# Performance work log

Hardware: AMD Instinct MI355X
Metric: run time of the kernel (lower is better)

The kernel has to match this reference:

```python
"""Bidirectional hybrid encoder trunk: DEPTH post-norm (DeepNorm) layers.

Each layer: one combined input projection whose columns are split into three
parallel head groups (short gated convolution, multi-scale centred pooling,
2-D Fourier mixing), each group RMS-normalised, concatenated and sent through
one output projection; then x <- LN(alpha*x + mix). Channel mixer: gated MLP
with a centred depthwise width-3 convolution on the gate branch before GELU;
x <- LN(alpha*x + ffn).

Input  x: (BATCH, SEQ, D_MODEL) float32
Output  : (BATCH, SEQ, D_MODEL)
"""
import jax, jax.numpy as jnp
from jax import lax

D_MODEL = 2048
BATCH = 8
SEQ = 4096
DEPTH = 2

HEAD_DIM = 128
D_MIX = D_MODEL
CONV_WIDTH = D_MIX // 2
POOL_WIDTH = D_MIX // 4
FOURIER_WIDTH = D_MIX // 4
POOL_WINDOWS = (2, 4, 8, 16)
POOL_GROUP = POOL_WIDTH // len(POOL_WINDOWS)
FOURIER_HEADS = FOURIER_WIDTH // HEAD_DIM
IN_COLS = 3 * CONV_WIDTH + POOL_WIDTH + FOURIER_WIDTH
D_FF = ((8 * D_MODEL // 3 + 255) // 256) * 256
ALPHA = (2.0 * DEPTH) ** 0.25
BETA = (8.0 * DEPTH) ** -0.25
LN_EPS = 1e-5
RMS_EPS = 1e-6


def layer_norm(x, g, b):
    xf = x.astype(jnp.float32)
    mu = jnp.mean(xf, axis=-1, keepdims=True)
    var = jnp.mean(jnp.square(xf - mu), axis=-1, keepdims=True)
    return ((xf - mu) * lax.rsqrt(var + LN_EPS)).astype(x.dtype) * g + b


def rms_norm(x, g):
    xf = x.astype(jnp.float32)
    ms = jnp.mean(jnp.square(xf), axis=-1, keepdims=True)
    return (xf * lax.rsqrt(ms + RMS_EPS)).astype(x.dtype) * g


def dwconv3_centred(h, w, b=None):
    hp = jnp.pad(h, ((0, 0), (1, 1), (0, 0)))
    y = hp[:, :-2] * w[0] + hp[:, 1:-1] * w[1] + hp[:, 2:] * w[2]
    return y if b is None else y + b


def multiscale_pool(h):
    bsz, s, c = h.shape
    hf = h.astype(jnp.float32)
    cs = jnp.concatenate([jnp.zeros((bsz, 1, c), jnp.float32), lax.cumsum(hf, axis=1)], axis=1)
    pos = jnp.arange(s)
    outs = []
    for gi, w in enumerate(POOL_WINDOWS):
        half = w // 2
        cg = cs[:, :, gi * POOL_GROUP:(gi + 1) * POOL_GROUP]
        hi = jnp.pad(cg[:, half:], ((0, 0), (0, half), (0, 0)), mode="edge")[:, :s]
        lo = jnp.pad(cg[:, :s - half], ((0, 0), (half, 0), (0, 0)))
        count = (jnp.minimum(pos + half, s) - jnp.maximum(pos - half, 0)).astype(jnp.float32)[None, :, None]
        outs.append((hi - lo) / count)
    pooled = jnp.concatenate(outs, axis=-1)
    return (pooled - hf).astype(h.dtype)


def fourier_mix(h):
    bsz, s, _ = h.shape
    hf = h.astype(jnp.float32).reshape(bsz, s, FOURIER_HEADS, HEAD_DIM)
    f = jnp.fft.fftn(hf, axes=(1, 3), norm="ortho").real
    return f.astype(h.dtype)


def setup_inputs(seed: int = 0) -> dict:
    key = jax.random.key(seed)
    ks = jax.random.split(key, 24)
    f32 = jnp.float32
    nrm = lambda k, shape, scale: jax.random.normal(k, shape, f32) * scale
    gain = lambda k, shape: 1.0 + 0.05 * jax.random.normal(k, shape, f32)
    bias = lambda k, shape: 0.02 * jax.random.normal(k, shape, f32)
    return {
        "x": jax.random.normal(ks[0], (BATCH, SEQ, D_MODEL), f32),
        "ln_in_g": gain(ks[1], (D_MODEL,)),
        "ln_in_b": bias(ks[2], (D_MODEL,)),
        "w_in": nrm(ks[3], (DEPTH, D_MODEL, IN_COLS), D_MODEL ** -0.5),
        "conv_a": nrm(ks[4], (DEPTH, 3, CONV_WIDTH), 3.0 ** -0.5),
        "pool_w": nrm(ks[5], (DEPTH, len(POOL_WINDOWS), POOL_GROUP, POOL_GROUP), POOL_GROUP ** -0.5),
        "pool_scale": gain(ks[6], (DEPTH, POOL_WIDTH)),
        "fourier_w": nrm(ks[7], (DEPTH, FOURIER_HEADS, HEAD_DIM, HEAD_DIM), HEAD_DIM ** -0.5),
        "mix_norm_g": gain(ks[8], (DEPTH, D_MIX)),
        "w_out": nrm(ks[9], (DEPTH, D_MIX, D_MODEL), BETA * D_MIX ** -0.5),
        "ln1_g": gain(ks[10], (DEPTH, D_MODEL)),
        "ln1_b": bias(ks[11], (DEPTH, D_MODEL)),
        "w_gate": nrm(ks[12], (DEPTH, D_MODEL, D_FF), D_MODEL ** -0.5),
        "w_up": nrm(ks[13], (DEPTH, D_MODEL, D_FF), D_MODEL ** -0.5),
        "ffn_conv_w": nrm(ks[14], (DEPTH, 3, D_FF), 3.0 ** -0.5),
        "ffn_conv_b": bias(ks[15], (DEPTH, D_FF)),
        "w_down": nrm(ks[16], (DEPTH, D_FF, D_MODEL), BETA * D_FF ** -0.5),
        "ln2_g": gain(ks[17], (DEPTH, D_MODEL)),
        "ln2_b": bias(ks[18], (DEPTH, D_MODEL)),
    }


def reference(x, ln_in_g, ln_in_b, w_in, conv_a, pool_w, pool_scale, fourier_w, mix_norm_g,
              w_out, ln1_g, ln1_b, w_gate, w_up, ffn_conv_w, ffn_conv_b, w_down, ln2_g, ln2_b):
    bsz, s, _ = x.shape
    x = layer_norm(x, ln_in_g, ln_in_b)
    c0, c1, c2 = CONV_WIDTH, 2 * CONV_WIDTH, 3 * CONV_WIDTH
    c3 = c2 + POOL_WIDTH
    for l in range(DEPTH):
        z = jnp.einsum("bsd,dc->bsc", x, w_in[l])
        gate_b, gate_c, v = z[..., :c0], z[..., c0:c1], z[..., c1:c2]
        y_a = gate_b * dwconv3_centred(gate_c * v, conv_a[l])
        pdiff = multiscale_pool(z[..., c2:c3]).reshape(bsz, s, len(POOL_WINDOWS), POOL_GROUP)
        y_b = jnp.einsum("bsgc,gcd->bsgd", pdiff, pool_w[l]).reshape(bsz, s, POOL_WIDTH) * pool_scale[l]
        fr = fourier_mix(z[..., c3:])
        y_c = jnp.einsum("bshc,hcd->bshd", fr, fourier_w[l]).reshape(bsz, s, FOURIER_WIDTH)
        g = mix_norm_g[l]
        mixed = jnp.concatenate([
            rms_norm(y_a, g[:c0]),
            rms_norm(y_b, g[c0:c0 + POOL_WIDTH]),
            rms_norm(y_c, g[c0 + POOL_WIDTH:]),
        ], axis=-1)
        mix_out = jnp.einsum("bsc,cd->bsd", mixed, w_out[l])
        x = layer_norm(ALPHA * x + mix_out, ln1_g[l], ln1_b[l])
        hg = dwconv3_centred(jnp.einsum("bsd,df->bsf", x, w_gate[l]), ffn_conv_w[l], ffn_conv_b[l])
        hu = jnp.einsum("bsd,df->bsf", x, w_up[l])
        ffn_out = jnp.einsum("bsf,fd->bsd", jax.nn.gelu(hg, approximate=False) * hu, w_down[l])
        x = layer_norm(ALPHA * x + ffn_out, ln2_g[l], ln2_b[l])
    return x
```

## Files before the change

### kernel.hip

```cpp
#include <hip/hip_runtime.h>
#include <hip/hip_cooperative_groups.h>
#include <cstdio>
#include <cstdint>
namespace cg = cooperative_groups;

#define LAS __attribute__((address_space(3)))
typedef unsigned short bf16_t;
typedef short bf16x8 __attribute__((ext_vector_type(8)));
typedef short s16x4 __attribute__((ext_vector_type(4)));
typedef float f32x4 __attribute__((ext_vector_type(4)));
typedef float f32x2 __attribute__((ext_vector_type(2)));
typedef unsigned u32x4 __attribute__((ext_vector_type(4)));
typedef unsigned u32x2 __attribute__((ext_vector_type(2)));

constexpr int D = 2048, BATCH = 8, SEQ = 4096, DEPTH = 2, M = BATCH * SEQ;
constexpr int NZ = 4608;
constexpr int ZC_GB = 0, ZC_GC = 1024, ZC_V = 2048, ZC_POOL = 3072, ZC_FR = 3584, ZC_FI = 4096;
constexpr int DFF = 5632, NGU = 2 * DFF;
constexpr float ALPHA = 1.4142135623730951f;
constexpr float LN_EPS = 1e-5f, RMS_EPS = 1e-6f;

constexpr size_t MiB = 1u << 20;
constexpr size_t WS_WIN = 0;
constexpr size_t WS_WO = 36 * MiB;
constexpr size_t WS_WGU = 52 * MiB;
constexpr size_t WS_WD = 140 * MiB;
constexpr size_t WS_PW = 184 * MiB;
constexpr size_t WS_XB = 185 * MiB;
constexpr size_t WS_BIG = 313 * MiB;
constexpr size_t WS_Z = WS_BIG;
constexpr size_t WS_MIX = WS_BIG + 288 * MiB;
constexpr size_t WS_YP = WS_BIG + 416 * MiB;
constexpr size_t WS_EDGE = WS_BIG + 480 * MiB;
constexpr size_t EDGE_ELEMS = (size_t)128 * 2 * 5632;
constexpr size_t WS_END = WS_EDGE + 18 * MiB;

#ifndef PHMASK
#define PHMASK 0xFFFF
#endif
#define PH(n) ((PHMASK >> (n)) & 1)
constexpr int LDS_BYTES = 155648;

__device__ __forceinline__ unsigned cvt_pk_bf16(float lo, float hi) { unsigned r; asm volatile("v_cvt_pk_bf16_f32 %0, %1, %2" : "=v"(r) : "v"(lo), "v"(hi)); return r; }
__device__ __forceinline__ bf16_t f2bf(float x) { return (bf16_t)(cvt_pk_bf16(x, 0.f) & 0xffffu); }
__device__ __forceinline__ float bf_lo(unsigned w) { return __uint_as_float(w << 16); }
__device__ __forceinline__ float bf_hi(unsigned w) { return __uint_as_float(w & 0xffff0000u); }
__device__ __forceinline__ float bf2f(bf16_t b) { return __uint_as_float(((unsigned)b) << 16); }
__device__ __forceinline__ void unpack8(const u32x4 w, float (&f)[8]) {
    f[0] = bf_lo(w.x); f[1] = bf_hi(w.x); f[2] = bf_lo(w.y); f[3] = bf_hi(w.y); f[4] = bf_lo(w.z); f[5] = bf_hi(w.z); f[6] = bf_lo(w.w); f[7] = bf_hi(w.w);
}
__device__ __forceinline__ int launder(int x) { asm volatile("" : "+v"(x)); return x; }
__device__ __forceinline__ float wave_sum(float v) {
#pragma unroll
    for (int o = 1; o < 64; o <<= 1) v += __shfl_xor(v, o);
    return v;
}

namespace pg8 {
constexpr int BM = 256, BK = 64, HALF = 128, HTB = HALF * BK * 2, STAGE_BYTES = 8 * HTB, NXCD = 8, WGM = 8;
__host__ __device__ __forceinline__ int lds_byte(int r, int c) { const int st = (r >> 4) * 2 + (c >> 5), rr = r & 15, cc = c & 31, ob = rr * 64 + cc * 2; return st * 1024 + (ob ^ (((ob >> 9) & 1) << 5)); }
__host__ __device__ __forceinline__ void stage_rc(int b, int& R, int& C) { const int st = b / 1024, sb = b % 1024, swz = sb ^ (((sb >> 9) & 1) << 5); R = (st >> 1) * 16 + swz / 64; C = (st & 1) * 32 + (swz % 64) / 2; }
__host__ __device__ __forceinline__ int perm32(int rho) { const int n = rho >> 4, i = rho & 15; return 8 * (i >> 2) + 4 * n + (i & 3); }

struct Unit { int pm, pn; };
struct Gemm { const bf16_t* A; const bf16_t* Bt; int M, N, K, lda; };

struct StaticOrder {
    int nM, nN, nwg, G, c;
    __device__ void init(int M_, int N_, int G_, int c_) { nM = M_ / BM; nN = N_ / BM; nwg = nM * nN; G = G_; c = c_; }
    __device__ bool next(int i, Unit& u) const {
        const long L = (long)i * G + c; if (L >= nwg) return false;
        int wgid = (int)L; { const int q = nwg / NXCD, r = nwg % NXCD, xcd = wgid % NXCD, off = wgid / NXCD; wgid = (xcd < r ? xcd * (q + 1) : r * (q + 1) + (xcd - r) * q) + off; }
        const int nig = WGM * nN, gid = wgid / nig, fm = gid * WGM, gsz = (nM - fm) < WGM ? (nM - fm) : WGM;
        u.pm = fm + ((wgid % nig) % gsz); u.pn = (wgid % nig) / gsz; return true;
    }
};

struct EpiBf16 {
    static constexpr bool PERM = true;
    bf16_t* O; int ldc;
    __device__ __forceinline__ void operator()(const f32x4 (&acc)[2][2][4][2], const Unit& u, int wr, int wc, int fr, int fq) const {
        const int row0 = u.pm * BM + wr * 64 + fr; const int col0 = u.pn * BM + wc * 32 + 8 * fq;
#pragma unroll
        for (int ai = 0; ai < 2; ++ai)
#pragma unroll
            for (int m = 0; m < 4; ++m) { bf16_t* rowp = O + (size_t)(row0 + ai * HALF + m * 16) * ldc + col0;
#pragma unroll
                for (int bj = 0; bj < 2; ++bj) { const f32x4 v0 = acc[ai][bj][m][0], v1 = acc[ai][bj][m][1];
                    u32x4 w; w.x = cvt_pk_bf16(v0[0], v0[1]); w.y = cvt_pk_bf16(v0[2], v0[3]); w.z = cvt_pk_bf16(v1[0], v1[1]); w.w = cvt_pk_bf16(v1[2], v1[3]);
                    *(u32x4*)(rowp + bj * HALF) = w; } }
    }
};
struct EpiRes {
    static constexpr bool PERM = false;
    float* X; int ldc; float alpha;
    __device__ __forceinline__ void operator()(const f32x4 (&acc)[2][2][4][2], const Unit& u, int wr, int wc, int fr, int fq) const {
        const int row0 = u.pm * BM + wr * 64 + fr, col0 = u.pn * BM + wc * 32 + 4 * fq;
#pragma unroll
        for (int ai = 0; ai < 2; ++ai)
#pragma unroll
            for (int m = 0; m < 4; ++m) { float* rowp = X + (size_t)(row0 + ai * HALF + m * 16) * ldc + col0;
#pragma unroll
                for (int bj = 0; bj < 2; ++bj)
#pragma unroll
                    for (int n = 0; n < 2; ++n) { f32x4* p = (f32x4*)(rowp + bj * HALF + n * 16); const f32x4 xv = *p; *p = xv * alpha + acc[ai][bj][m][n]; }
                asm volatile("" ::: "memory"); }
    }
};

__device__ __forceinline__ f32x2 gelu_pk(f32x2 v) {
    const f32x2 av = __builtin_elementwise_abs(v), d = av * 0.2316418882f + 1.0f;
    f32x2 t; t.x = __builtin_amdgcn_rcpf(d.x); t.y = __builtin_amdgcn_rcpf(d.y);
    f32x2 q = t * 0.5307027145f + (-0.7265760135f); q = q * t + 0.7107068705f; q = q * t + (-0.142248368f); q = q * t + 0.127414796f; q = q * t;
    const f32x2 s = (v * v) * (-0.72134752044f);
    f32x2 e; e.x = __builtin_amdgcn_exp2f(s.x); e.y = __builtin_amdgcn_exp2f(s.y);
    const f32x2 m = v * (q * e), r = v - m;
    f32x2 o; o.x = v.x < 0.f ? m.x : r.x; o.y = v.y < 0.f ? m.y : r.y; return o;
}
__device__ __forceinline__ f32x4 gelu4(f32x4 v) { const f32x2 a = gelu_pk((f32x2){v.x, v.y}), b = gelu_pk((f32x2){v.z, v.w}); return (f32x4){a.x, a.y, b.x, b.y}; }
__device__ __forceinline__ float dpp_ror1(float x) { return __builtin_bit_cast(float, __builtin_amdgcn_update_dpp(0, __builtin_bit_cast(int, x), 0x121, 0xf, 0xf, false)); }
__device__ __forceinline__ float dpp_rol1(float x) { return __builtin_bit_cast(float, __builtin_amdgcn_update_dpp(0, __builtin_bit_cast(int, x), 0x12F, 0xf, 0xf, false)); }
__device__ __forceinline__ f32x4 ror4(f32x4 v) { return (f32x4){dpp_ror1(v.x), dpp_ror1(v.y), dpp_ror1(v.z), dpp_ror1(v.w)}; }
__device__ __forceinline__ f32x4 rol4(f32x4 v) { return (f32x4){dpp_rol1(v.x), dpp_rol1(v.y), dpp_rol1(v.z), dpp_rol1(v.w)}; }
__device__ __forceinline__ f32x4 sel4(bool c, f32x4 a, f32x4 b) { return (f32x4){c ? a.x : b.x, c ? a.y : b.y, c ? a.z : b.z, c ? a.w : b.w}; }

struct EpiGU {
    static constexpr bool PERM = true;
    bf16_t* H; int ldh; const float* cw; const float* cb; int dff; float* EG; float* EP; float* EU; LAS float* halo;
    __device__ __forceinline__ void operator()(const f32x4 (&acc)[2][2][4][2], const Unit& u, int wr, int wc, int fr, int fq) const {
        const int fl = wc * 32 + 8 * fq, f0 = u.pn * HALF + fl;
#pragma unroll
        for (int ai = 0; ai < 2; ++ai) { LAS float* hp = halo + ((ai * 2 + wr) * 2) * 128 + fl;
            if (fr == 0) { *(LAS f32x4*)(hp) = acc[ai][0][0][0]; *(LAS f32x4*)(hp + 4) = acc[ai][0][0][1]; }
            if (fr == 15) { *(LAS f32x4*)(hp + 128) = acc[ai][0][3][0]; *(LAS f32x4*)(hp + 132) = acc[ai][0][3][1]; } }
        asm volatile("s_waitcnt lgkmcnt(0)" ::: "memory"); __builtin_amdgcn_s_barrier(); asm volatile("" ::: "memory");
        const f32x4 zero4 = (f32x4){0.f, 0.f, 0.f, 0.f};
#pragma unroll
        for (int n = 0; n < 2; ++n) {
            const f32x4 w0 = *(const f32x4*)(cw + f0 + 4 * n), w1 = *(const f32x4*)(cw + dff + f0 + 4 * n), w2 = *(const f32x4*)(cw + 2 * dff + f0 + 4 * n), bb = *(const f32x4*)(cb + f0 + 4 * n);
#pragma unroll
            for (int ai = 0; ai < 2; ++ai) {
                const int idx = ai * 2 + wr;
                const f32x4 hprev = (idx > 0) ? *(const LAS f32x4*)(halo + ((idx - 1) * 2 + 1) * 128 + fl + 4 * n) : zero4;
                const f32x4 hnext = (idx < 3) ? *(const LAS f32x4*)(halo + ((idx + 1) * 2) * 128 + fl + 4 * n) : zero4;
                f32x4 rr[4], rl[4];
#pragma unroll
                for (int m = 0; m < 4; ++m) { rr[m] = ror4(acc[ai][0][m][n]); rl[m] = rol4(acc[ai][0][m][n]); }
#pragma unroll
                for (int m = 0; m < 4; ++m) {
                    const f32x4 pv = sel4(fr == 0, m > 0 ? rr[m > 0 ? m - 1 : 0] : hprev, rr[m]);
                    const f32x4 nx = sel4(fr == 15, m < 3 ? rl[m < 3 ? m + 1 : 3] : hnext, rl[m]);
                    const f32x4 y = w0 * pv + w1 * acc[ai][0][m][n] + w2 * nx + bb;
                    if (ai == 0 && m == 0) { if (wr == 0 && fr == 0) { const size_t eo = ((size_t)u.pm * 2 + 0) * dff + f0 + 4 * n; *(f32x4*)(EG + eo) = acc[0][0][0][n]; *(f32x4*)(EP + eo) = y; *(f32x4*)(EU + eo) = acc[0][1][0][n]; } }
                    if (ai == 1 && m == 3) { if (wr == 1 && fr == 15) { const size_t eo = ((size_t)u.pm * 2 + 1) * dff + f0 + 4 * n; *(f32x4*)(EG + eo) = acc[1][0][3][n]; *(f32x4*)(EP + eo) = y; *(f32x4*)(EU + eo) = acc[1][1][3][n]; } }
                    const f32x4 o = gelu4(y) * acc[ai][1][m][n];
                    u32x2 w; w.x = cvt_pk_bf16(o.x, o.y); w.y = cvt_pk_bf16(o.z, o.w);
                    *(u32x2*)(H + (size_t)(u.pm * BM + ai * HALF + wr * 64 + m * 16 + fr) * ldh + f0 + 4 * n) = w;
                }
            }
        }
    }
};

template <class Epi, bool ALIGN_EPI>
__device__ __forceinline__ void gemm_phase(LAS unsigned char* lds, const Gemm g, const StaticOrder& S, const Epi& E) {
    const int tid = launder(threadIdx.x), wid = __builtin_amdgcn_readfirstlane(tid >> 6), lane = tid & 63, wr = wid >> 2, wc = wid & 3, fr = lane & 15, fq = lane >> 4;
    const int K = g.K, nt = K / BK, lda = g.lda;
    unsigned voffA[2], voffB[2];
#pragma unroll
    for (int i = 0; i < 2; ++i) { int R, C; stage_rc(tid * 16 + i * 8192, R, C); const int Rb = Epi::PERM ? ((R & ~31) + perm32(R & 31)) : R;
        voffA[i] = (unsigned)(R * lda + C) * 2u; voffB[i] = (unsigned)(Rb * K + C) * 2u; }
    const size_t kstep = (size_t)(BK * 2);
    const size_t hstepA = (size_t)HALF * lda * 2, hstepB = (size_t)HALF * K * 2;
    const size_t tstepA = 2 * hstepA, tstepB = 2 * hstepB;
    const unsigned ldsw = (unsigned)wid * 1024u;
    const int aoff = lds_byte(wr * 64 + fr, fq * 8), boff = lds_byte(wc * 32 + fr, fq * 8);
#define PG8_SA(b, h) (((b) * 2 + (h)) * HTB)
#define PG8_SB(b, h) ((4 + (b) * 2 + (h)) * HTB)
#define PG8_STAGE(bufoff, gbase, voff) do { _Pragma("unroll") for (int _i = 0; _i < 2; ++_i) \
        __builtin_amdgcn_global_load_lds((const unsigned*)((const char*)(gbase) + (voff)[_i]), (LAS unsigned*)(lds + (bufoff) + ldsw + _i * 8192), 16, 0, 0); } while (0)
#define PG8_LDA(dst, b, h) do { _Pragma("unroll") for (int m = 0; m < 4; ++m) _Pragma("unroll") for (int k = 0; k < 2; ++k) dst[m][k] = *(const LAS bf16x8*)(lds + PG8_SA(b, h) + aoff + m * 2048 + k * 1024); } while (0)
#define PG8_LDB(dst, b, h) do { _Pragma("unroll") for (int n = 0; n < 2; ++n) _Pragma("unroll") for (int k = 0; k < 2; ++k) dst[n][k] = *(const LAS bf16x8*)(lds + PG8_SB(b, h) + boff + n * 2048 + k * 1024); } while (0)
#define PG8_MMA(ai, bj, At, Bt) do { __builtin_amdgcn_s_setprio(1); _Pragma("unroll") for (int m = 0; m < 4; ++m) _Pragma("unroll") for (int n = 0; n < 2; ++n) _Pragma("unroll") for (int k = 0; k < 2; ++k) \
        acc[ai][bj][m][n] = __builtin_amdgcn_mfma_f32_16x16x32_bf16(Bt[n][k], At[m][k], acc[ai][bj][m][n], 0, 0, 0); __builtin_amdgcn_s_setprio(0); } while (0)
#define PG8_WAIT_V(n) asm volatile("s_waitcnt vmcnt(" #n ")" ::: "memory")
#define PG8_WAIT_L(n) asm volatile("s_waitcnt lgkmcnt(" #n ")" ::: "memory")
#define PG8_BAR __builtin_amdgcn_s_barrier()
#define PG8_SCHED __builtin_amdgcn_sched_barrier(0)
    Unit cur, nxt; int ui = 0;
    if (!S.next(0, cur)) return;
    f32x4 acc[2][2][4][2];
#pragma unroll
    for (int a = 0; a < 2; ++a)
#pragma unroll
        for (int b = 0; b < 2; ++b)
#pragma unroll
            for (int m = 0; m < 4; ++m)
#pragma unroll
                for (int n = 0; n < 2; ++n) acc[a][b][m][n] = (f32x4){0.f, 0.f, 0.f, 0.f};
    bf16x8 At[4][2], B0[2][2], B1[2][2];
    const char* cA = (const char*)g.A + (size_t)cur.pm * tstepA; const char* cB = (const char*)g.Bt + (size_t)cur.pn * tstepB;
    PG8_STAGE(PG8_SB(0, 0), cB, voffB); PG8_STAGE(PG8_SB(0, 1), cB + hstepB, voffB); PG8_STAGE(PG8_SA(0, 0), cA, voffA); PG8_STAGE(PG8_SA(0, 1), cA + hstepA, voffA);
    if (wr == 1) PG8_BAR;
    PG8_WAIT_V(2); PG8_BAR;
    PG8_STAGE(PG8_SB(1, 0), cB + kstep, voffB); PG8_STAGE(PG8_SA(1, 0), cA + kstep, voffA); PG8_STAGE(PG8_SB(1, 1), cB + hstepB + kstep, voffB);
    PG8_WAIT_V(6); PG8_BAR;
    for (;;) {
        const bool has_next = S.next(ui + 1, nxt);
        const char* nA = has_next ? (const char*)g.A + (size_t)nxt.pm * tstepA : cA; const char* nB = has_next ? (const char*)g.Bt + (size_t)nxt.pn * tstepB : cB;
        for (int t = 0; t < nt; t += 2) {
            const bool last = (t == nt - 2);
            const char* a1 = cA + (size_t)(t + 1) * kstep;
            const char* a2 = last ? nA : cA + (size_t)(t + 2) * kstep; const char* b2 = last ? nB : cB + (size_t)(t + 2) * kstep;
            const char* a3 = a2 + kstep; const char* b3 = b2 + kstep;
            PG8_LDB(B0, 0, 0); PG8_LDB(B1, 0, 1); PG8_SCHED; PG8_LDA(At, 0, 0); PG8_STAGE(PG8_SA(1, 1), a1 + hstepA, voffA);
            PG8_WAIT_V(8); PG8_WAIT_L(0); PG8_BAR; PG8_MMA(0, 0, At, B0); PG8_MMA(0, 1, At, B1); PG8_BAR; PG8_SCHED;
            PG8_LDA(At, 0, 1); PG8_STAGE(PG8_SB(0, 0), b2, voffB); PG8_STAGE(PG8_SB(0, 1), b2 + hstepB, voffB); PG8_STAGE(PG8_SA(0, 0), a2, voffA);
            PG8_WAIT_V(8); PG8_WAIT_L(0); PG8_BAR; PG8_MMA(1, 0, At, B0); PG8_MMA(1, 1, At, B1); PG8_BAR; PG8_SCHED;
            PG8_LDB(B0, 1, 0); PG8_LDB(B1, 1, 1); PG8_SCHED; PG8_LDA(At, 1, 0); PG8_STAGE(PG8_SA(0, 1), a2 + hstepA, voffA);
            PG8_WAIT_V(8); PG8_WAIT_L(0); PG8_BAR; PG8_MMA(0, 0, At, B0); PG8_MMA(0, 1, At, B1); PG8_BAR; PG8_SCHED;
            PG8_LDA(At, 1, 1); PG8_STAGE(PG8_SB(1, 0), b3, voffB); PG8_STAGE(PG8_SB(1, 1), b3 + hstepB, voffB); PG8_STAGE(PG8_SA(1, 0), a3, voffA);
            PG8_WAIT_V(8); PG8_WAIT_L(0); PG8_BAR; PG8_MMA(1, 0, At, B0); PG8_MMA(1, 1, At, B1); PG8_BAR; PG8_SCHED;
        }
        if constexpr (ALIGN_EPI) { if (wr == 0) PG8_BAR; }
        E(acc, cur, wr, wc, fr, fq);
        if (!has_next) break;
#pragma unroll
        for (int a = 0; a < 2; ++a)
#pragma unroll
            for (int b = 0; b < 2; ++b)
#pragma unroll
                for (int m = 0; m < 4; ++m)
#pragma unroll
                    for (int n = 0; n < 2; ++n) acc[a][b][m][n] = (f32x4){0.f, 0.f, 0.f, 0.f};
        cur = nxt; cA = nA; cB = nB; ++ui;
        if constexpr (ALIGN_EPI) { if (wr == 1) PG8_BAR; }
    }
    PG8_WAIT_V(0);
    if constexpr (!ALIGN_EPI) { if (wr == 0) PG8_BAR; }
    PG8_BAR;
#undef PG8_SA
#undef PG8_SB
#undef PG8_STAGE
#undef PG8_LDA
#undef PG8_LDB
#undef PG8_MMA
#undef PG8_WAIT_V
#undef PG8_WAIT_L
#undef PG8_BAR
#undef PG8_SCHED
}
}

struct Args { const float* in[19]; float* out; unsigned char* ws; };

#define LDS_WAIT() asm volatile("s_waitcnt lgkmcnt(0)" ::: "memory")

__device__ __forceinline__ void p0_transpose_item(const float* W, int K, int pitch, int nblk, bf16_t* WT, int row_off, LAS float* scr, int item, int lane, int il = 0) {
    const int kb = item / nblk, nb = item % nblk, k0 = 64 * kb, n0 = 32 * nb;
    const int rbase = il ? ((n0 >> 7) * 256 + (n0 & 127) + (il == 2 ? 128 : 0)) : row_off + n0;
#pragma unroll 8
    for (int i = 0; i < 32; ++i) { const int kk = 2 * i + (lane >> 5); scr[kk * 33 + (lane & 31)] = W[(size_t)(k0 + kk) * pitch + n0 + (lane & 31)]; }
    LDS_WAIT(); asm volatile("" ::: "memory");
    const int c = lane & 7;
#pragma unroll
    for (int j = 0; j < 4; ++j) { const int n = (lane >> 3) + 8 * j; const LAS float* s = scr + (8 * c) * 33 + n;
        u32x4 o; o.x = cvt_pk_bf16(s[0 * 33], s[1 * 33]); o.y = cvt_pk_bf16(s[2 * 33], s[3 * 33]); o.z = cvt_pk_bf16(s[4 * 33], s[5 * 33]); o.w = cvt_pk_bf16(s[6 * 33], s[7 * 33]);
        *(u32x4*)(WT + (size_t)(rbase + n) * K + k0 + 8 * c) = o; }
    LDS_WAIT(); asm volatile("" ::: "memory");
}

template <int MODE>
__device__ __forceinline__ void ln_row(const float* xrow, const bf16_t* xbrow, const bf16_t* yrow, const float* g, const float* b, float* of, bf16_t* ob, int lane) {
    f32x4 v[8]; float s = 0.f;
    if (MODE == 1) {
        const u32x2* xr = (const u32x2*)xbrow + lane; const u32x2* yr = (const u32x2*)yrow + lane; u32x2 xv[8], yv[8];
#pragma unroll
        for (int j = 0; j < 8; ++j) { xv[j] = xr[64 * j]; yv[j] = yr[64 * j]; }
#pragma unroll
        for (int j = 0; j < 8; ++j) { v[j] = (f32x4){bf_lo(xv[j].x), bf_hi(xv[j].x), bf_lo(xv[j].y), bf_hi(xv[j].y)} * ALPHA + (f32x4){bf_lo(yv[j].x), bf_hi(yv[j].x), bf_lo(yv[j].y), bf_hi(yv[j].y)}; s += (v[j].x + v[j].y) + (v[j].z + v[j].w); }
    } else {
        const f32x4* xr = (const f32x4*)xrow + lane;
#pragma unroll
        for (int j = 0; j < 8; ++j) { v[j] = xr[64 * j]; s += (v[j].x + v[j].y) + (v[j].z + v[j].w); }
    }
    const float mean = wave_sum(s) * (1.f / D); float s2 = 0.f;
#pragma unroll
    for (int j = 0; j < 8; ++j) { v[j] = v[j] - mean; s2 += (v[j].x * v[j].x + v[j].y * v[j].y) + (v[j].z * v[j].z + v[j].w * v[j].w); }
    const float rstd = 1.f / sqrtf(wave_sum(s2) * (1.f / D) + LN_EPS);
    const f32x4* gp = (const f32x4*)g + lane; const f32x4* bp = (const f32x4*)b + lane;
#pragma unroll
    for (int j = 0; j < 8; ++j) { const f32x4 o = v[j] * rstd * gp[64 * j] + bp[64 * j];
        if (of) ((f32x4*)of + lane)[64 * j] = o;
        if (ob) { u32x2 w; w.x = cvt_pk_bf16(o.x, o.y); w.y = cvt_pk_bf16(o.z, o.w); ((u32x2*)ob + lane)[64 * j] = w; } }
}

__global__ void __launch_bounds__(512, 2) fwd_kernel(Args args) {
    extern __shared__ __attribute__((aligned(16))) unsigned char lds_raw[];
    LAS unsigned char* lds = (LAS unsigned char*)lds_raw;
    cg::grid_group grid = cg::this_grid();
    const int tid0 = threadIdx.x, wave = __builtin_amdgcn_readfirstlane(tid0 >> 6);
    const int G = gridDim.x, bid = blockIdx.x;
    const int gw = bid * 8 + wave, NGW = G * 8;
    unsigned char* ws = args.ws;
    float* X = args.out;
    bf16_t* XB = (bf16_t*)(ws + WS_XB);
    bf16_t* Z = (bf16_t*)(ws + WS_Z);
    bf16_t* MIX = (bf16_t*)(ws + WS_MIX);
    bf16_t* YP = (bf16_t*)(ws + WS_YP);
    bf16_t* HB = (bf16_t*)(ws + WS_BIG);
    bf16_t* Y2 = (bf16_t*)(ws + WS_BIG + 352 * MiB);
    float* EDG = (float*)(ws + WS_EDGE);
    bf16_t* PWT = (bf16_t*)(ws + WS_PW);
    bf16_t* Y1 = (bf16_t*)(ws + WS_Z);

    if (PH(0)) {
        const int tid = launder(tid0), lane = tid & 63;
        for (int it = bid; it < 256; it += G) {
            const int l = it >> 7, h = (it >> 5) & 3, cs = (it >> 4) & 1, kc = it & 15;
            LAS float* CW = (LAS float*)lds;
            {
                const int c = tid >> 2, d0 = (tid & 3) * 32;
                float a[32];
#pragma unroll
                for (int j = 0; j < 32; ++j) a[j] = 0.f;
                const float* Wf = args.in[7] + ((size_t)(l * 4 + h) * 128) * 128 + d0;
                for (int cp = 0; cp < 128; ++cp) {
                    const float fr_ = (float)((c * cp) & 127) * (1.f / 128.f);
                    const float tw = cs ? -__builtin_amdgcn_sinf(fr_) : __builtin_amdgcn_cosf(fr_);
                    const f32x4* wr_ = (const f32x4*)(Wf + (size_t)cp * 128);
#pragma unroll
                    for (int j = 0; j < 8; ++j) { const f32x4 w = wr_[j]; a[4 * j] += tw * w.x; a[4 * j + 1] += tw * w.y; a[4 * j + 2] += tw * w.z; a[4 * j + 3] += tw * w.w; }
                }
#pragma unroll
                for (int j = 0; j < 32; ++j) CW[c * 128 + d0 + j] = a[j] * 0.08838834764831845f;
            }
            __syncthreads();
            {
                const int k = kc * 128 + (tid & 127), d0 = (tid >> 7) * 32;
                float a[32];
#pragma unroll
                for (int j = 0; j < 32; ++j) a[j] = 0.f;
                const float* wrow = args.in[3] + ((size_t)l * D + k) * 4096 + 3584 + h * 128;
                for (int c4 = 0; c4 < 32; ++c4) {
                    const f32x4 wv = *(const f32x4*)(wrow + 4 * c4);
#pragma unroll
                    for (int cc = 0; cc < 4; ++cc) { const float av = wv[cc]; const LAS f32x4* cwp = (const LAS f32x4*)(CW + (4 * c4 + cc) * 128 + d0);
#pragma unroll
                        for (int j = 0; j < 8; ++j) { const f32x4 w = cwp[j]; a[4 * j] += av * w.x; a[4 * j + 1] += av * w.y; a[4 * j + 2] += av * w.z; a[4 * j + 3] += av * w.w; } }
                }
                bf16_t* dst = (bf16_t*)(ws + WS_WIN) + ((size_t)l * NZ + ZC_FR + cs * 512 + h * 128 + d0) * D + k;
#pragma unroll
                for (int j = 0; j < 32; ++j) dst[(size_t)j * D] = f2bf(a[j]);
            }
            __syncthreads();
        }
        {
            LAS float* scr = (LAS float*)(lds + wave * 16384);
            constexpr int I_IN = 32 * 112, I_O = 32 * 64, I_G = 32 * 176, I_D = 88 * 64, I_L = I_IN + I_O + 2 * I_G + I_D;
            for (int it = gw; it < 2 * I_L; it += NGW) {
                const int l = it / I_L; int r = it - l * I_L;
                if (r < I_IN) { p0_transpose_item(args.in[3] + (size_t)l * D * 4096, D, 4096, 112, (bf16_t*)(ws + WS_WIN) + (size_t)l * NZ * D, 0, scr, r, lane); continue; } r -= I_IN;
                if (r < I_O) { p0_transpose_item(args.in[9] + (size_t)l * D * D, D, D, 64, (bf16_t*)(ws + WS_WO) + (size_t)l * D * D, 0, scr, r, lane); continue; } r -= I_O;
                if (r < I_G) { p0_transpose_item(args.in[12] + (size_t)l * D * DFF, D, DFF, 176, (bf16_t*)(ws + WS_WGU) + (size_t)l * NGU * D, 0, scr, r, lane, 1); continue; } r -= I_G;
                if (r < I_G) { p0_transpose_item(args.in[13] + (size_t)l * D * DFF, D, DFF, 176, (bf16_t*)(ws + WS_WGU) + (size_t)l * NGU * D, DFF, scr, r, lane, 2); continue; } r -= I_G;
                p0_transpose_item(args.in[16] + (size_t)l * DFF * D, DFF, D, 64, (bf16_t*)(ws + WS_WD) + (size_t)l * D * DFF, 0, scr, r, lane);
            }
        }
        for (int i = bid * 512 + tid; i < 2 * 4 * 128 * 128; i += G * 512) { const int c = i & 127, d = (i >> 7) & 127, lg = i >> 14; PWT[i] = f2bf(args.in[5][((size_t)lg * 128 + c) * 128 + d]); }
        for (int m = gw; m < M; m += NGW) ln_row<0>(args.in[0] + (size_t)m * D, nullptr, nullptr, args.in[1], args.in[2], nullptr, XB + (size_t)m * D, lane);
    }
    grid.sync();

    for (int l = 0; l < DEPTH; ++l) {
        if (PH(1)) {
            pg8::Gemm g{XB, (const bf16_t*)(ws + WS_WIN) + (size_t)l * NZ * D, M, NZ, D, D}; pg8::StaticOrder S; S.init(M, NZ, G, bid);
            pg8::EpiBf16 E{Z, NZ};
            pg8::gemm_phase<pg8::EpiBf16, true>(lds, g, S, E);
        }
        grid.sync();
        if (PH(2)) {
            const int tid = launder(tid0), lane = tid & 63;
            const float* gmix = args.in[8] + (size_t)l * D;
            LAS unsigned char* M1p = lds;
            LAS unsigned char* tile = lds + 128 * 272;
            for (int i = tid; i < 128 * 128; i += 512) {
                const int o = i >> 7, ks_ = (i >> 5) & 3, kq = (i >> 3) & 3, e = (i >> 2) & 1, q = i & 3;
                const int ro = o >> 6, k1 = o & 63, ri = ks_ >> 1, t1 = (ks_ & 1) * 32 + 16 * e + 4 * kq + q;
                const float fr_ = (float)((k1 * t1) & 63) * (1.f / 64.f);
                const float c = __builtin_amdgcn_cosf(fr_) * 0.125f, s = __builtin_amdgcn_sinf(fr_) * 0.125f;
                const float v = (ro == ri) ? c : (ro == 0 ? s : -s);
                *(LAS bf16_t*)(M1p + o * 272 + (i & 127) * 2) = f2bf(v);
            }
            __syncthreads();
            const int fr = lane & 15, fq = lane >> 4, qq = fr >> 2, pp = fr & 3;
            for (int it = bid; it < 1024; it += G) {
                const int b = it >> 7, t2 = (it >> 1) & 63, half = it & 1;
#pragma unroll
                for (int i = 0; i < 8; ++i) { const int idx = tid + 512 * i, row = idx >> 6, ch = idx & 63, ri = ch >> 5, cc = ch & 31;
                    const u32x4 v = *(const u32x4*)(Z + (size_t)(b * SEQ + 64 * row + t2) * NZ + ZC_FR + ri * 512 + half * 256 + cc * 8);
                    *(LAS u32x4*)(tile + row * 1056 + ri * 512 + cc * 16) = v; }
                __syncthreads();
                f32x4 acc[8][2];
#pragma unroll
                for (int a = 0; a < 8; ++a) { acc[a][0] = (f32x4){0.f, 0.f, 0.f, 0.f}; acc[a][1] = (f32x4){0.f, 0.f, 0.f, 0.f}; }
#pragma unroll
                for (int ks_ = 0; ks_ < 4; ++ks_) {
                    const int ri = ks_ >> 1, T0 = (ks_ & 1) * 32;
                    bf16x8 bfrag[2];
#pragma unroll
                    for (int nb = 0; nb < 2; ++nb) {
                        const int cb = (ri * 256 + 32 * wave + nb * 16 + 4 * pp) * 2;
                        const s16x4 lo = __builtin_amdgcn_ds_read_tr16_b64_v4i16((LAS s16x4*)(tile + (T0 + 4 * fq + qq) * 1056 + cb));
                        const s16x4 hi = __builtin_amdgcn_ds_read_tr16_b64_v4i16((LAS s16x4*)(tile + (T0 + 16 + 4 * fq + qq) * 1056 + cb));
                        bfrag[nb] = (bf16x8){lo.x, lo.y, lo.z, lo.w, hi.x, hi.y, hi.z, hi.w};
                    }
#pragma unroll
                    for (int ob = 0; ob < 8; ++ob) {
                        const bf16x8 af = *(const LAS bf16x8*)(M1p + (ob * 16 + fr) * 272 + (ks_ * 32 + fq * 8) * 2);
                        acc[ob][0] = __builtin_amdgcn_mfma_f32_16x16x32_bf16(af, bfrag[0], acc[ob][0], 0, 0, 0);
                        acc[ob][1] = __builtin_amdgcn_mfma_f32_16x16x32_bf16(af, bfrag[1], acc[ob][1], 0, 0, 0);
                    }
                }
#pragma unroll
                for (int ob = 0; ob < 4; ++ob)
#pragma unroll
                    for (int e = 0; e < 4; ++e) {
                        const int k1 = ob * 16 + 4 * fq + e;
                        const float fr_ = (float)(k1 * t2) * (1.f / 4096.f);
                        const float ct = __builtin_amdgcn_cosf(fr_), st = __builtin_amdgcn_sinf(fr_);
                        bf16_t* dst = YP + ((size_t)((b * 64 + k1) * 64 + t2)) * 1024 + half * 256 + 32 * wave + fr;
#pragma unroll
                        for (int nb = 0; nb < 2; ++nb) {
                            const float yr = acc[ob][nb][e], yi = acc[ob + 4][nb][e];
                            dst[nb * 16] = f2bf(yr * ct + yi * st);
                            dst[512 + nb * 16] = f2bf(yi * ct - yr * st);
                        }
                    }
                __syncthreads();
            }
            {
                LAS unsigned char* Ht = lds;
                LAS unsigned char* Pt = lds + 48 * 1040;
                LAS float* red = (LAS float*)(lds + 48 * 1040 + 32 * 1040);
                const bf16_t* pw = PWT + (size_t)l * 4 * 128 * 128;
                const float* pscale = args.in[6] + (size_t)l * 512;
                const int g_ = wave >> 1, dh = wave & 1;
                for (int it = bid; it < M / 32; it += G) {
                    const int r0 = it * 32, t0 = r0 & (SEQ - 1);
#pragma unroll
                    for (int i = 0; i < 6; ++i) { const int idx = tid + 512 * i, row = idx >> 6, ch = idx & 63; const int t = t0 - 8 + row;
                        u32x4 v = (u32x4){0u, 0u, 0u, 0u};
                        if (t >= 0 && t < SEQ) v = *(const u32x4*)(Z + (size_t)(r0 - 8 + row) * NZ + ZC_POOL + ch * 8);
                        *(LAS u32x4*)(Ht + row * 1040 + ch * 16) = v; }
                    __syncthreads();
                    {
                        const int c = tid, gi = c >> 7, hf = 1 << gi;
                        float s = 0.f;
                        for (int j = -hf; j < hf; ++j) s += bf2f(*(const LAS bf16_t*)(Ht + (8 + j) * 1040 + c * 2));
                        for (int tt = 0; tt < 32; ++tt) {
                            const int t = t0 + tt;
                            const int hi_ = (t + hf < SEQ) ? t + hf : SEQ, lo_ = (t - hf > 0) ? t - hf : 0;
                            const float cnt = (float)(hi_ - lo_);
                            const float hc = bf2f(*(const LAS bf16_t*)(Ht + (8 + tt) * 1040 + c * 2));
                            *(LAS bf16_t*)(Pt + tt * 1040 + c * 2) = f2bf(s / cnt - hc);
                            s += bf2f(*(const LAS bf16_t*)(Ht + (8 + tt + hf) * 1040 + c * 2)) - bf2f(*(const LAS bf16_t*)(Ht + (8 + tt - hf) * 1040 + c * 2));
                        }
                    }
                    __syncthreads();
                    f32x4 acc[2][4];
#pragma unroll
                    for (int a = 0; a < 2; ++a)
#pragma unroll
                        for (int n = 0; n < 4; ++n) acc[a][n] = (f32x4){0.f, 0.f, 0.f, 0.f};
#pragma unroll
                    for (int ks_ = 0; ks_ < 4; ++ks_) {
                        bf16x8 tf[2];
#pragma unroll
                        for (int mb = 0; mb < 2; ++mb) tf[mb] = *(const LAS bf16x8*)(Pt + (mb * 16 + fr) * 1040 + (g_ * 128 + ks_ * 32 + fq * 8) * 2);
#pragma unroll
                        for (int nb = 0; nb < 4; ++nb) {
                            const bf16x8 wf = *(const bf16x8*)(pw + ((size_t)(g_ * 128 + dh * 64 + nb * 16 + fr)) * 128 + ks_ * 32 + fq * 8);
                            acc[0][nb] = __builtin_amdgcn_mfma_f32_16x16x32_bf16(wf, tf[0], acc[0][nb], 0, 0, 0);
                            acc[1][nb] = __builtin_amdgcn_mfma_f32_16x16x32_bf16(wf, tf[1], acc[1][nb], 0, 0, 0);
                        }
                    }
                    float ssq[2] = {0.f, 0.f};
#pragma unroll
                    for (int nb = 0; nb < 4; ++nb) { const f32x4 sc = *(const f32x4*)(pscale + g_ * 128 + dh * 64 + nb * 16 + 4 * fq);
#pragma unroll
                        for (int mb = 0; mb < 2; ++mb) { acc[mb][nb] = acc[mb][nb] * sc; const f32x4 v = acc[mb][nb]; ssq[mb] += (v.x * v.x + v.y * v.y) + (v.z * v.z + v.w * v.w); } }
#pragma unroll
                    for (int mb = 0; mb < 2; ++mb) { ssq[mb] += __shfl_xor(ssq[mb], 16); ssq[mb] += __shfl_xor(ssq[mb], 32); if (fq == 0) red[(mb * 16 + fr) * 8 + wave] = ssq[mb]; }
                    __syncthreads();
#pragma unroll
                    for (int mb = 0; mb < 2; ++mb) {
                        const LAS f32x4* rp = (const LAS f32x4*)(red + (mb * 16 + fr) * 8); const f32x4 ra = rp[0], rb = rp[1];
                        const float tot = ((ra.x + ra.y) + (ra.z + ra.w)) + ((rb.x + rb.y) + (rb.z + rb.w));
                        const float rstd = 1.f / sqrtf(tot * (1.f / 512.f) + RMS_EPS);
                        bf16_t* orow = MIX + (size_t)(r0 + mb * 16 + fr) * D + 1024 + g_ * 128 + dh * 64 + 4 * fq;
#pragma unroll
                        for (int nb = 0; nb < 4; ++nb) { const f32x4 gm = *(const f32x4*)(gmix + 1024 + g_ * 128 + dh * 64 + nb * 16 + 4 * fq); const f32x4 o = acc[mb][nb] * rstd * gm;
                            u32x2 w; w.x = cvt_pk_bf16(o.x, o.y); w.y = cvt_pk_bf16(o.z, o.w); *(u32x2*)(orow + nb * 16) = w; }
                    }
                    __syncthreads();
                }
            }
            {
                const float* ca = args.in[4] + (size_t)l * 3 * 1024;
                float a0[16], a1[16], a2[16], gm[16];
#pragma unroll
                for (int h = 0; h < 2; ++h)
#pragma unroll
                    for (int j = 0; j < 8; ++j) { const int c = h * 512 + lane * 8 + j; a0[h * 8 + j] = ca[c]; a1[h * 8 + j] = ca[1024 + c]; a2[h * 8 + j] = ca[2048 + c]; gm[h * 8 + j] = gmix[c]; }
                for (int run = gw; run < M / 16; run += NGW) {
                    const int r0 = run * 16, t0 = r0 & (SEQ - 1);
                    float up[16], uc[16], un[16];
#define LOAD_U(dst, r) do { _Pragma("unroll") for (int h = 0; h < 2; ++h) { const bf16_t* zp = Z + (size_t)(r) * NZ + h * 512 + lane * 8; \
                        float c_[8], v_[8]; unpack8(*(const u32x4*)(zp + ZC_GC), c_); unpack8(*(const u32x4*)(zp + ZC_V), v_); \
                        _Pragma("unroll") for (int j = 0; j < 8; ++j) dst[h * 8 + j] = c_[j] * v_[j]; } } while (0)
                    if (t0 > 0) { LOAD_U(up, r0 - 1); } else {
#pragma unroll
                        for (int j = 0; j < 16; ++j) up[j] = 0.f; }
                    LOAD_U(uc, r0);
                    for (int i = 0; i < 16; ++i) {
                        const int r = r0 + i;
                        if (t0 + i < SEQ - 1) { LOAD_U(un, r + 1); } else {
#pragma unroll
                            for (int j = 0; j < 16; ++j) un[j] = 0.f; }
                        float y[16]; float ss = 0.f;
#pragma unroll
                        for (int h = 0; h < 2; ++h) { float gb[8]; unpack8(*(const u32x4*)(Z + (size_t)r * NZ + ZC_GB + h * 512 + lane * 8), gb);
#pragma unroll
                            for (int j = 0; j < 8; ++j) { const int k = h * 8 + j; y[k] = gb[j] * (a0[k] * up[k] + a1[k] * uc[k] + a2[k] * un[k]); ss += y[k] * y[k]; } }
                        const float rstd = 1.f / sqrtf(wave_sum(ss) * (1.f / 1024.f) + RMS_EPS);
#pragma unroll
                        for (int h = 0; h < 2; ++h) { u32x4 w;
                            w.x = cvt_pk_bf16(y[h * 8 + 0] * rstd * gm[h * 8 + 0], y[h * 8 + 1] * rstd * gm[h * 8 + 1]); w.y = cvt_pk_bf16(y[h * 8 + 2] * rstd * gm[h * 8 + 2], y[h * 8 + 3] * rstd * gm[h * 8 + 3]);
                            w.z = cvt_pk_bf16(y[h * 8 + 4] * rstd * gm[h * 8 + 4], y[h * 8 + 5] * rstd * gm[h * 8 + 5]); w.w = cvt_pk_bf16(y[h * 8 + 6] * rstd * gm[h * 8 + 6], y[h * 8 + 7] * rstd * gm[h * 8 + 7]);
                            *(u32x4*)(MIX + (size_t)r * D + h * 512 + lane * 8) = w; }
#pragma unroll
                        for (int j = 0; j < 16; ++j) { up[j] = uc[j]; uc[j] = un[j]; }
                    }
#undef LOAD_U
                }
            }
        }
        grid.sync();
        if (PH(3)) {
            const int tid = launder(tid0), lane = tid & 63;
            const float* gmix = args.in[8] + (size_t)l * D;
            LAS unsigned char* M2p = lds;
            LAS unsigned char* tile = lds + 64 * 272;
            LAS float* red = (LAS float*)(lds + 64 * 272 + 64 * 2080);
            for (int i = tid; i < 64 * 128; i += 512) {
                const int o = i >> 7, ks_ = (i >> 5) & 3, kq = (i >> 3) & 3, e = (i >> 2) & 1, q = i & 3;
                const int ri = ks_ >> 1, t2 = (ks_ & 1) * 32 + 16 * e + 4 * kq + q;
                const float fr_ = (float)((o * t2) & 63) * (1.f / 64.f);
                const float v = (ri == 0 ? __builtin_amdgcn_cosf(fr_) : __builtin_amdgcn_sinf(fr_)) * 0.125f;
                *(LAS bf16_t*)(M2p + o * 272 + (i & 127) * 2) = f2bf(v);
            }
            __syncthreads();
            const int fr = lane & 15, fq = lane >> 4, qq = fr >> 2, pp = fr & 3;
            for (int it = bid; it < 512; it += G) {
                const int b = it >> 6, k1 = it & 63;
                const bf16_t* src = YP + (size_t)((b * 64 + k1) * 64) * 1024;
#pragma unroll
                for (int i = 0; i < 16; ++i) { const int idx = tid + 512 * i, row = idx >> 7, ch = idx & 127;
                    *(LAS u32x4*)(tile + row * 2080 + ch * 16) = *(const u32x4*)(src + (size_t)row * 1024 + ch * 8); }
                __syncthreads();
                f32x4 acc[4][4];
#pragma unroll
                for (int a = 0; a < 4; ++a)
#pragma unroll
                    for (int n = 0; n < 4; ++n) acc[a][n] = (f32x4){0.f, 0.f, 0.f, 0.f};
#pragma unroll
                for (int ks_ = 0; ks_ < 4; ++ks_) {
                    const int ri = ks_ >> 1, T0 = (ks_ & 1) * 32;
                    bf16x8 af[4];
#pragma unroll
                    for (int ob = 0; ob < 4; ++ob) af[ob] = *(const LAS bf16x8*)(M2p + (ob * 16 + fr) * 272 + (ks_ * 32 + fq * 8) * 2);
#pragma unroll
                    for (int nb = 0; nb < 4; ++nb) {
                        const int cb = (ri * 512 + 64 * wave + nb * 16 + 4 * pp) * 2;
                        const s16x4 lo = __builtin_amdgcn_ds_read_tr16_b64_v4i16((LAS s16x4*)(tile + (T0 + 4 * fq + qq) * 2080 + cb));
                        const s16x4 hi = __builtin_amdgcn_ds_read_tr16_b64_v4i16((LAS s16x4*)(tile + (T0 + 16 + 4 * fq + qq) * 2080 + cb));
                        const bf16x8 bf = (bf16x8){lo.x, lo.y, lo.z, lo.w, hi.x, hi.y, hi.z, hi.w};
#pragma unroll
                        for (int ob = 0; ob < 4; ++ob) acc[ob][nb] = __builtin_amdgcn_mfma_f32_16x16x32_bf16(af[ob], bf, acc[ob][nb], 0, 0, 0);
                    }
                }
#pragma unroll
                for (int ob = 0; ob < 4; ++ob)
#pragma unroll
                    for (int e = 0; e < 4; ++e) {
                        float s = 0.f;
#pragma unroll
                        for (int nb = 0; nb < 4; ++nb) s += acc[ob][nb][e] * acc[ob][nb][e];
                        s += __shfl_xor(s, 1); s += __shfl_xor(s, 2); s += __shfl_xor(s, 4); s += __shfl_xor(s, 8);
                        if (fr == 0) red[(ob * 16 + 4 * fq + e) * 8 + wave] = s;
                    }
                __syncthreads();
                float gmv[4];
#pragma unroll
                for (int nb = 0; nb < 4; ++nb) gmv[nb] = gmix[1536 + 64 * wave + nb * 16 + fr];
#pragma unroll
                for (int ob = 0; ob < 4; ++ob)
#pragma unroll
                    for (int e = 0; e < 4; ++e) {
                        const int k2 = ob * 16 + 4 * fq + e;
                        const LAS f32x4* rp = (const LAS f32x4*)(red + k2 * 8); const f32x4 ra = rp[0], rb = rp[1];
                        const float tot = ((ra.x + ra.y) + (ra.z + ra.w)) + ((rb.x + rb.y) + (rb.z + rb.w));
                        const float rstd = 1.f / sqrtf(tot * (1.f / 512.f) + RMS_EPS);
                        bf16_t* orow = MIX + (size_t)(b * SEQ + k1 + 64 * k2) * D + 1536 + 64 * wave + fr;
#pragma unroll
                        for (int nb = 0; nb < 4; ++nb) orow[nb * 16] = f2bf(acc[ob][nb][e] * rstd * gmv[nb]);
                    }
                __syncthreads();
            }
        }
        grid.sync();
        if (PH(4)) {
            pg8::Gemm g{MIX, (const bf16_t*)(ws + WS_WO) + (size_t)l * D * D, M, D, D, D}; pg8::StaticOrder S; S.init(M, D, G, bid);
            pg8::EpiBf16 E{Y1, D};
            pg8::gemm_phase<pg8::EpiBf16, true>(lds, g, S, E);
        }
        grid.sync();
        if (PH(5)) { const int lane = launder(tid0) & 63; for (int m = gw; m < M; m += NGW) ln_row<1>(nullptr, XB + (size_t)m * D, Y1 + (size_t)m * D, args.in[10] + (size_t)l * D, args.in[11] + (size_t)l * D, nullptr, XB + (size_t)m * D, lane); }
        grid.sync();
        if (PH(6)) {
            pg8::Gemm g{XB, (const bf16_t*)(ws + WS_WGU) + (size_t)l * NGU * D, M, NGU, D, D}; pg8::StaticOrder S; S.init(M, NGU, G, bid);
            pg8::EpiGU E{HB, DFF, args.in[14] + (size_t)l * 3 * DFF, args.in[15] + (size_t)l * DFF, DFF, EDG, EDG + EDGE_ELEMS, EDG + 2 * EDGE_ELEMS, (LAS float*)(lds + pg8::STAGE_BYTES)};
            pg8::gemm_phase<pg8::EpiGU, true>(lds, g, S, E);
        }
        grid.sync();
        if (PH(7)) {
            const int tid = launder(tid0);
            const float* cw = args.in[14] + (size_t)l * 3 * DFF;
            constexpr int NCH = DFF / 4;
            for (int idx = bid * 512 + tid; idx < 128 * 2 * NCH; idx += G * 512) {
                const int ch = idx % NCH, pe = idx / NCH, e = pe & 1, pm = pe >> 1, f = ch * 4;
                if (e == 0 ? ((pm & 15) == 0) : ((pm & 15) == 15)) continue;
                const size_t eo = (size_t)pe * DFF + f, no = (size_t)(e == 0 ? (pm - 1) * 2 + 1 : (pm + 1) * 2) * DFF + f;
                const f32x4 wv = *(const f32x4*)(cw + (e == 0 ? 0 : 2 * DFF) + f);
                const f32x4 y = *(const f32x4*)(EDG + EDGE_ELEMS + eo) + wv * *(const f32x4*)(EDG + no);
                const f32x4 o = pg8::gelu4(y) * *(const f32x4*)(EDG + 2 * EDGE_ELEMS + eo);
                u32x2 w; w.x = cvt_pk_bf16(o.x, o.y); w.y = cvt_pk_bf16(o.z, o.w);
                *(u32x2*)(HB + (size_t)(pm * 256 + (e == 0 ? 0 : 255)) * DFF + f) = w;
            }
        }
        grid.sync();
        if (PH(8)) {
            pg8::Gemm g{HB, (const bf16_t*)(ws + WS_WD) + (size_t)l * D * DFF, M, D, DFF, DFF}; pg8::StaticOrder S; S.init(M, D, G, bid);
            pg8::EpiBf16 E{Y2, D};
            pg8::gemm_phase<pg8::EpiBf16, true>(lds, g, S, E);
        }
        grid.sync();
        if (PH(9)) { const int lane = launder(tid0) & 63; float* const fo = (l == DEPTH - 1) ? X : nullptr; bf16_t* const bo = (l == DEPTH - 1) ? nullptr : XB;
            for (int m = gw; m < M; m += NGW) ln_row<1>(nullptr, XB + (size_t)m * D, Y2 + (size_t)m * D, args.in[17] + (size_t)l * D, args.in[18] + (size_t)l * D, fo ? fo + (size_t)m * D : nullptr, bo ? bo + (size_t)m * D : nullptr, lane); }
        grid.sync();
    }
}

extern "C" void kernel_launch(void* const* d_in, const int* in_sizes, int n_in, void* d_out, int out_size, void* d_ws, size_t ws_size, hipStream_t stream) {
    static int grid_blocks = 0;
    if (grid_blocks == 0) {
        if (n_in != 19 || out_size != M * D || ws_size < WS_END) { fprintf(stderr, "kernel_launch: unexpected shapes (n_in %d, out %d, ws %zu, need %zu)\n", n_in, out_size, ws_size, (size_t)WS_END); grid_blocks = -1; return; }
        int dev = 0, cus = 0, per_cu = 0;
        (void)hipGetDevice(&dev);
        (void)hipDeviceGetAttribute(&cus, hipDeviceAttributeMultiprocessorCount, dev);
        if (hipFuncSetAttribute((const void*)fwd_kernel, hipFuncAttributeMaxDynamicSharedMemorySize, LDS_BYTES) != hipSuccess) { fprintf(stderr, "kernel_launch: hipFuncSetAttribute failed\n"); grid_blocks = -1; return; }
        if (hipOccupancyMaxActiveBlocksPerMultiprocessor(&per_cu, (const void*)fwd_kernel, 512, LDS_BYTES) != hipSuccess || per_cu < 1) { fprintf(stderr, "kernel_launch: occupancy query failed (%d)\n", per_cu); (void)hipGetLastError(); per_cu = 1; }
        grid_blocks = cus * per_cu;
        if (grid_blocks > 256) grid_blocks = 256;
    }
    if (grid_blocks < 0) return;
    Args a{};
    for (int i = 0; i < 19; ++i) a.in[i] = (const float*)d_in[i];
    a.out = (float*)d_out; a.ws = (unsigned char*)d_ws;
    void* kargs[] = {&a};
    hipError_t e = hipLaunchCooperativeKernel((const void*)fwd_kernel, dim3(grid_blocks), dim3(512), kargs, LDS_BYTES, stream);
    if (e != hipSuccess) fprintf(stderr, "cooperative launch failed: %s (grid %d)\n", hipGetErrorString(e), grid_blocks);
}
```

Measured before the change: 7.089 ms.

## Replace cooperative grid syncs with hierarchical per-XCD atomic barrier

Swaps the cooperative-groups grid.sync calls between the phases of the persistent kernel for a custom two-level barrier. Blocks first arrive on a counter for their own XCD, then the last arrival of each XCD joins a top-level counter, and release is broadcast through generation words. The aim is to cut grid-wide barrier latency and contention on a single global counter across the 8 XCDs. In exchange it adds spin-with-timeout logic, relies on reading the hardware XCC id register, and needs a barrier area in the workspace that block 0 zeroes. That zeroing races with the first barrier use, which only the preceding grid.sync keeps safe.

```diff
diff --git a/kernel.hip b/kernel.hip
--- a/kernel.hip
+++ b/kernel.hip
@@ -33,7 +33,8 @@
 constexpr size_t WS_YP = WS_BIG + 416 * MiB;
 constexpr size_t WS_EDGE = WS_BIG + 480 * MiB;
 constexpr size_t EDGE_ELEMS = (size_t)128 * 2 * 5632;
-constexpr size_t WS_END = WS_EDGE + 18 * MiB;
+constexpr size_t WS_BAR = WS_EDGE + 18 * MiB;
+constexpr size_t WS_END = WS_BAR + 1 * MiB;
 
 #ifndef PHMASK
 #define PHMASK 0xFFFF
@@ -252,6 +253,74 @@
 }
 }
 
+#define XB_TMO      128
+#define XB_XCNT(j)  (256  + 64 * (j))
+#define XB_XSUB(j)  (1280 + 64 * (j))
+#define XB_XGEN(j)  (2304 + 64 * (j))
+#define XB_TOP      3328
+#define XB_TOPGEN   3392
+#define XCD_BAR_WORDS 3456
+#define XB_SPIN_CAP (1u << 18)
+
+__device__ __forceinline__ unsigned xb_ld(unsigned* p)              { return __hip_atomic_load(p, __ATOMIC_RELAXED, __HIP_MEMORY_SCOPE_AGENT); }
+__device__ __forceinline__ unsigned xb_add(unsigned* p, unsigned v) { return __hip_atomic_fetch_add(p, v, __ATOMIC_RELAXED, __HIP_MEMORY_SCOPE_AGENT); }
+__device__ __forceinline__ unsigned xb_xcc_id() { return (unsigned)__builtin_amdgcn_s_getreg((3 << 11) | 20) & 0xFu; }
+#define XB_SPIN(cond, bar) do { unsigned _sp = 0; while (cond) { __builtin_amdgcn_s_sleep(1); \
+    if ((++_sp & 255u) == 0u) { if (xb_ld(&(bar)[XB_TMO])) break; if (_sp > XB_SPIN_CAP) { atomicAdd(&(bar)[XB_TMO], 1u); break; } } } } while (0)
+
+struct XcdBarrier {
+    unsigned* bar; unsigned x;
+    volatile LAS unsigned* st;
+};
+
+__device__ __forceinline__ XcdBarrier xcd_barrier_post(unsigned* bar, volatile LAS unsigned* st) {
+    XcdBarrier b; b.bar = bar; b.x = xb_xcc_id(); b.st = st;
+    if (threadIdx.x == 0) (void)xb_add(&bar[XB_XCNT(b.x)], 1u);
+    return b;
+}
+__device__ __forceinline__ void xcd_barrier_complete(unsigned* bar, unsigned x, unsigned& nloc, unsigned& nx) {
+    const unsigned G = gridDim.x * gridDim.y * gridDim.z;
+    unsigned sum, cnt, mine, sp = 0u;
+    for (;;) {
+        sum = 0u; cnt = 0u; mine = 0u;
+#pragma unroll
+        for (unsigned j = 0; j < 16; ++j) { const unsigned c = xb_ld(&bar[XB_XCNT(j)]); sum += c; cnt += (c > 0u) ? 1u : 0u; mine = (j == x) ? c : mine; }
+        if (sum == G) break;
+        __builtin_amdgcn_s_sleep(1);
+        if ((++sp & 255u) == 0u) { if (xb_ld(&bar[XB_TMO])) break; if (sp > XB_SPIN_CAP) { atomicAdd(&bar[XB_TMO], 1u); break; } }
+    }
+    nloc = mine > 0u ? mine : 1u; nx = cnt > 0u ? cnt : 1u;
+}
+
+__device__ __forceinline__ void xcd_barrier(const XcdBarrier& b) {
+    asm volatile("s_waitcnt vmcnt(0)" ::: "memory");
+    __syncthreads();
+    if (threadIdx.x == 0) {
+        unsigned* bar = b.bar;
+        __builtin_amdgcn_s_waitcnt(0);
+        unsigned nloc = b.st[0], nx = b.st[1];
+        if (nloc == 0u) { xcd_barrier_complete(bar, b.x, nloc, nx); b.st[0] = nloc; b.st[1] = nx; }
+        const unsigned old = xb_add(&bar[XB_XSUB(b.x)], 1u);
+        const unsigned gen = old / nloc;
+        if (old + 1u == (gen + 1u) * nloc) {
+            __builtin_amdgcn_fence(__ATOMIC_RELEASE, "agent");
+            asm volatile("s_waitcnt vmcnt(0)" ::: "memory");
+            const unsigned og = xb_add(&bar[XB_TOP], 1u);
+            const unsigned tg = og / nx;
+            if (og + 1u == (tg + 1u) * nx) xb_add(&bar[XB_TOPGEN], 1u);
+            else XB_SPIN(xb_ld(&bar[XB_TOPGEN]) == tg, bar);
+            __builtin_amdgcn_fence(__ATOMIC_ACQUIRE, "agent");
+            xb_add(&bar[XB_XGEN(b.x)], 1u);
+            asm volatile("s_waitcnt vmcnt(0)" ::: "memory");
+        } else {
+            XB_SPIN(xb_ld(&bar[XB_XGEN(b.x)]) == gen, bar);
+            __builtin_amdgcn_fence(__ATOMIC_ACQUIRE, "agent");
+            asm volatile("s_waitcnt vmcnt(0)" ::: "memory");
+        }
+    }
+    __syncthreads();
+}
+
 struct Args { const float* in[19]; float* out; unsigned char* ws; };
 
 #define LDS_WAIT() asm volatile("s_waitcnt lgkmcnt(0)" ::: "memory")
@@ -311,6 +380,10 @@
     bf16_t* HB = (bf16_t*)(ws + WS_BIG);
     bf16_t* Y2 = (bf16_t*)(ws + WS_BIG + 352 * MiB);
     float* EDG = (float*)(ws + WS_EDGE);
+    unsigned* BARW = (unsigned*)(ws + WS_BAR);
+    volatile LAS unsigned* bar_st = (volatile LAS unsigned*)(lds + LDS_BYTES - 64);
+    if (tid0 < 2) bar_st[tid0] = 0u;
+    if (bid == 0) for (int i = tid0; i < XCD_BAR_WORDS; i += 512) __hip_atomic_store(BARW + i, 0u, __ATOMIC_RELAXED, __HIP_MEMORY_SCOPE_AGENT);
     bf16_t* PWT = (bf16_t*)(ws + WS_PW);
     bf16_t* Y1 = (bf16_t*)(ws + WS_Z);
 
@@ -371,6 +444,7 @@
         for (int m = gw; m < M; m += NGW) ln_row<0>(args.in[0] + (size_t)m * D, nullptr, nullptr, args.in[1], args.in[2], nullptr, XB + (size_t)m * D, lane);
     }
     grid.sync();
+    const XcdBarrier xbar = xcd_barrier_post(BARW, bar_st);
 
     for (int l = 0; l < DEPTH; ++l) {
         if (PH(1)) {
@@ -378,7 +452,7 @@
             pg8::EpiBf16 E{Z, NZ};
             pg8::gemm_phase<pg8::EpiBf16, true>(lds, g, S, E);
         }
-        grid.sync();
+        xcd_barrier(xbar);
         if (PH(2)) {
             const int tid = launder(tid0), lane = tid & 63;
             const float* gmix = args.in[8] + (size_t)l * D;
@@ -546,7 +620,7 @@
                 }
             }
         }
-        grid.sync();
+        xcd_barrier(xbar);
         if (PH(3)) {
             const int tid = launder(tid0), lane = tid & 63;
             const float* gmix = args.in[8] + (size_t)l * D;
@@ -619,21 +693,21 @@
                 __syncthreads();
             }
         }
-        grid.sync();
+        xcd_barrier(xbar);
         if (PH(4)) {
             pg8::Gemm g{MIX, (const bf16_t*)(ws + WS_WO) + (size_t)l * D * D, M, D, D, D}; pg8::StaticOrder S; S.init(M, D, G, bid);
             pg8::EpiBf16 E{Y1, D};
             pg8::gemm_phase<pg8::EpiBf16, true>(lds, g, S, E);
         }
-        grid.sync();
+        xcd_barrier(xbar);
         if (PH(5)) { const int lane = launder(tid0) & 63; for (int m = gw; m < M; m += NGW) ln_row<1>(nullptr, XB + (size_t)m * D, Y1 + (size_t)m * D, args.in[10] + (size_t)l * D, args.in[11] + (size_t)l * D, nullptr, XB + (size_t)m * D, lane); }
-        grid.sync();
+        xcd_barrier(xbar);
         if (PH(6)) {
             pg8::Gemm g{XB, (const bf16_t*)(ws + WS_WGU) + (size_t)l * NGU * D, M, NGU, D, D}; pg8::StaticOrder S; S.init(M, NGU, G, bid);
             pg8::EpiGU E{HB, DFF, args.in[14] + (size_t)l * 3 * DFF, args.in[15] + (size_t)l * DFF, DFF, EDG, EDG + EDGE_ELEMS, EDG + 2 * EDGE_ELEMS, (LAS float*)(lds + pg8::STAGE_BYTES)};
             pg8::gemm_phase<pg8::EpiGU, true>(lds, g, S, E);
         }
-        grid.sync();
+        xcd_barrier(xbar);
         if (PH(7)) {
             const int tid = launder(tid0);
             const float* cw = args.in[14] + (size_t)l * 3 * DFF;
@@ -649,16 +723,16 @@
                 *(u32x2*)(HB + (size_t)(pm * 256 + (e == 0 ? 0 : 255)) * DFF + f) = w;
             }
         }
-        grid.sync();
+        xcd_barrier(xbar);
         if (PH(8)) {
             pg8::Gemm g{HB, (const bf16_t*)(ws + WS_WD) + (size_t)l * D * DFF, M, D, DFF, DFF}; pg8::StaticOrder S; S.init(M, D, G, bid);
             pg8::EpiBf16 E{Y2, D};
             pg8::gemm_phase<pg8::EpiBf16, true>(lds, g, S, E);
         }
-        grid.sync();
+        xcd_barrier(xbar);
         if (PH(9)) { const int lane = launder(tid0) & 63; float* const fo = (l == DEPTH - 1) ? X : nullptr; bf16_t* const bo = (l == DEPTH - 1) ? nullptr : XB;
             for (int m = gw; m < M; m += NGW) ln_row<1>(nullptr, XB + (size_t)m * D, Y2 + (size_t)m * D, args.in[17] + (size_t)l * D, args.in[18] + (size_t)l * D, fo ? fo + (size_t)m * D : nullptr, bo ? bo + (size_t)m * D : nullptr, lane); }
-        grid.sync();
+        xcd_barrier(xbar);
     }
 }
 
```

Result: faster. 6.804 ms (-4.0%).
